# Kernel optimization log

Hardware: AMD Instinct MI355X
Metric: run time of the kernel (lower is better)

The kernel has to match this reference:

```python
"""Two layers of a chunk-causal hybrid streaming-encoder trunk (Hymba-style parallel head groups).

Each layer: RMSNorm -> one combined input projection whose columns are split between
  (A) an HGRN2 gated linear recurrence group (8 heads, 128x128 state, chunkwise form) and
  (B) an S5 diagonal complex state-space group (64 channel groups of 16, 64-dim state each,
      zero-order hold, associative scan, GELU + GLU),
with per-group output normalisation, concatenation over head groups and one output projection;
then RMSNorm -> gated MLP with a causal depthwise convolution (width 3) on the gate branch.
16 learned meta tokens are prepended before layer 0 and dropped at the end; final RMSNorm.

Inputs : x (BATCH, SEQ, D_MODEL) float32 plus learned parameters (see setup_inputs).
Output : (BATCH, SEQ, D_MODEL).
"""
import math
import jax, jax.numpy as jnp
from jax import lax

D_MODEL = 2048
BATCH = 16
SEQ = 2048
DEPTH = 2

CHUNK = 64
N_META = 16
META_PAD = (-N_META) % CHUNK
D_HG = D_MODEL // 2
HG_HEADS = 8
HG_DK = D_HG // HG_HEADS
D_S5 = D_MODEL - D_HG
S5_GROUP = 16
S5_GROUPS = D_S5 // S5_GROUP
S5_STATE = 64
D_IN = 4 * D_HG + D_S5
D_FF = 5632
CONV_W = 3
EPS = 1e-6
F_FLOOR = 1e-6
DT_MIN = 1e-3
DT_MAX = 1e-1


def rmsnorm(x, g):
    xf = x.astype(jnp.float32)
    y = xf * lax.rsqrt(jnp.mean(xf * xf, axis=-1, keepdims=True) + EPS)
    return (y * g.astype(jnp.float32)).astype(x.dtype)


def hgrn2_mixer(q, f_logit, i, g_out, lb, gain):
    """HGRN2: S_t = diag(f_t) S_{t-1} + (1 - f_t) i_t^T, o_t = S_t^T q_t, computed chunkwise.
    q, f_logit, i, g_out: (B, L, D_HG); lb: (D_HG,) lower bound; gain: (D_HG,)."""
    f32 = jnp.float32
    b_sz, seq_len, _ = q.shape
    z = f_logit.astype(f32)
    lb = lb.astype(f32)
    f = lb + (1.0 - lb) * jax.nn.sigmoid(z)
    log_f = jnp.log(jnp.maximum(f, F_FLOOR))
    k = (1.0 - lb) * jax.nn.sigmoid(-z)
    qf = jax.nn.silu(q.astype(f32))
    v = i.astype(f32)
    lp = seq_len + META_PAD
    n_chunks = lp // CHUNK

    def to_chunks(t):
        t = jnp.pad(t, ((0, 0), (META_PAD, 0), (0, 0)))
        return t.reshape(b_sz, n_chunks, CHUNK, HG_HEADS, HG_DK).transpose(1, 0, 3, 2, 4)

    causal = jnp.tril(jnp.ones((CHUNK, CHUNK), dtype=bool))[:, :, None]

    def step(state, inp):
        qc, kc, vc, gc = inp
        b = jnp.cumsum(gc, axis=2)
        b_last = b[:, :, -1:, :]
        o_inter = jnp.einsum('bhtd,bhde->bhte', qc * jnp.exp(b), state)
        diff = b[:, :, :, None, :] - b[:, :, None, :, :]
        decay = jnp.exp(jnp.where(causal, diff, -jnp.inf))
        scores = jnp.einsum('bhtd,bhsd,bhtsd->bhts', qc, kc, decay)
        o_intra = jnp.einsum('bhts,bhse->bhte', scores, vc)
        new_state = (jnp.exp(b_last[:, :, 0, :])[..., None] * state
                     + jnp.einsum('bhsd,bhse->bhde', kc * jnp.exp(b_last - b), vc))
        return new_state, o_inter + o_intra

    s0 = jnp.zeros((b_sz, HG_HEADS, HG_DK, HG_DK), f32)
    _, o = lax.scan(step, s0, (to_chunks(qf), to_chunks(k), to_chunks(v), to_chunks(log_f)))
    o = o.transpose(1, 0, 3, 2, 4).reshape(b_sz, lp, HG_HEADS, HG_DK)[:, META_PAD:]
    o = o * lax.rsqrt(jnp.mean(o * o, axis=-1, keepdims=True) + EPS) * gain.astype(f32).reshape(HG_HEADS, HG_DK)
    return o.reshape(b_sz, seq_len, D_HG) * jax.nn.silu(g_out.astype(f32))


def _complex_scan_combine(e1, e2):
    a1r, a1i, b1r, b1i = e1
    a2r, a2i, b2r, b2i = e2
    ar = a2r * a1r - a2i * a1i
    ai = a2r * a1i + a2i * a1r
    a2r_, a2i_ = a2r[:, None], a2i[:, None]
    br = a2r_ * b1r - a2i_ * b1i + b2r
    bi = a2r_ * b1i + a2i_ * b1r + b2i
    return (ar, ai, br, bi)


def s5_mixer(u, lam_re, lam_im, log_step, b_re, b_im, c_re, c_im, d_skip, w_glu, b_glu, gain):
    """S5 MIMO diagonal SSM per group of 16 channels, ZOH discretisation, associative scan.
    u: (B, L, D_S5). Returns (B, L, D_S5)."""
    f32 = jnp.float32
    b_sz, seq_len, _ = u.shape
    uf = u.astype(f32)
    ug = uf.reshape(b_sz, seq_len, S5_GROUPS, S5_GROUP)
    a_re = jnp.minimum(lam_re.astype(f32), -1e-4)
    a_im = lam_im.astype(f32)
    dt = jnp.exp(log_step.astype(f32))[:, None]
    mag = jnp.exp(a_re * dt)
    ab_re = mag * jnp.cos(a_im * dt)
    ab_im = mag * jnp.sin(a_im * dt)
    den = a_re * a_re + a_im * a_im
    x_re, x_im = ab_re - 1.0, ab_im
    z_re = (x_re * a_re + x_im * a_im) / den
    z_im = (x_im * a_re - x_re * a_im) / den
    br, bi = b_re.astype(f32), b_im.astype(f32)
    bb_re = z_re[..., None] * br - z_im[..., None] * bi
    bb_im = z_re[..., None] * bi + z_im[..., None] * br
    bu_re = jnp.einsum('blgh,gph->lbgp', ug, bb_re)
    bu_im = jnp.einsum('blgh,gph->lbgp', ug, bb_im)
    a_seq_re = jnp.broadcast_to(ab_re[None], (seq_len, S5_GROUPS, S5_STATE))
    a_seq_im = jnp.broadcast_to(ab_im[None], (seq_len, S5_GROUPS, S5_STATE))
    _, _, st_re, st_im = lax.associative_scan(_complex_scan_combine, (a_seq_re, a_seq_im, bu_re, bu_im), axis=0)
    y = (jnp.einsum('lbgp,ghp->blgh', st_re, c_re.astype(f32))
         - jnp.einsum('lbgp,ghp->blgh', st_im, c_im.astype(f32)))
    y = y.reshape(b_sz, seq_len, D_S5) + d_skip.astype(f32) * uf
    y = jax.nn.gelu(y)
    y = y * jax.nn.sigmoid(y @ w_glu.astype(f32) + b_glu.astype(f32))
    return rmsnorm(y, gain)


def conv_ffn(h, w_gate, w_up, conv_w, conv_b, w_down):
    """Gated MLP with a causal depthwise convolution (width 3) between up-projection and activation."""
    a = h @ w_gate
    seq_len = a.shape[1]
    ap = jnp.pad(a, ((0, 0), (CONV_W - 1, 0), (0, 0)))
    conv = conv_b
    for j in range(CONV_W):
        conv = conv + conv_w[j] * ap[:, j:j + seq_len]
    return (jax.nn.silu(conv) * (h @ w_up)) @ w_down


def setup_inputs(seed: int = 0) -> dict:
    key = jax.random.key(seed)
    ks = jax.random.split(key, 32)
    f32 = jnp.float32

    def nrm(k, shape, s):
        return s * jax.random.normal(k, shape, f32)

    lam_im0 = jnp.pi * jnp.arange(S5_STATE, dtype=f32)
    return {
        "x": nrm(ks[0], (BATCH, SEQ, D_MODEL), 1.0),
        "meta_tokens": nrm(ks[1], (N_META, D_MODEL), 1.0),
        "lb_logits": nrm(ks[2], (DEPTH, D_HG), 0.1),
        "norm_mix": 1.0 + nrm(ks[3], (DEPTH, D_MODEL), 0.01),
        "w_in": nrm(ks[4], (DEPTH, D_MODEL, D_IN), D_MODEL ** -0.5),
        "hg_norm": 1.0 + nrm(ks[5], (DEPTH, D_HG), 0.01),
        "s5_lambda_re": -0.5 + nrm(ks[6], (DEPTH, S5_GROUPS, S5_STATE), 0.01),
        "s5_lambda_im": lam_im0 + nrm(ks[7], (DEPTH, S5_GROUPS, S5_STATE), 0.01),
        "s5_log_step": jax.random.uniform(ks[8], (DEPTH, S5_GROUPS), f32, math.log(DT_MIN), math.log(DT_MAX)),
        "s5_b_re": nrm(ks[9], (DEPTH, S5_GROUPS, S5_STATE, S5_GROUP), (2 * S5_GROUP) ** -0.5),
        "s5_b_im": nrm(ks[10], (DEPTH, S5_GROUPS, S5_STATE, S5_GROUP), (2 * S5_GROUP) ** -0.5),
        "s5_c_re": nrm(ks[11], (DEPTH, S5_GROUPS, S5_GROUP, S5_STATE), S5_STATE ** -0.5),
        "s5_c_im": nrm(ks[12], (DEPTH, S5_GROUPS, S5_GROUP, S5_STATE), S5_STATE ** -0.5),
        "s5_d": nrm(ks[13], (DEPTH, D_S5), 0.5),
        "w_glu": nrm(ks[14], (DEPTH, D_S5, D_S5), D_S5 ** -0.5),
        "b_glu": nrm(ks[15], (DEPTH, D_S5), 0.01),
        "s5_norm": 1.0 + nrm(ks[16], (DEPTH, D_S5), 0.01),
        "w_out": nrm(ks[17], (DEPTH, D_HG + D_S5, D_MODEL), (D_HG + D_S5) ** -0.5),
        "norm_ffn": 1.0 + nrm(ks[18], (DEPTH, D_MODEL), 0.01),
        "w_ffn_gate": nrm(ks[19], (DEPTH, D_MODEL, D_FF), D_MODEL ** -0.5),
        "w_ffn_up": nrm(ks[20], (DEPTH, D_MODEL, D_FF), D_MODEL ** -0.5),
        "ffn_conv_w": nrm(ks[21], (DEPTH, CONV_W, D_FF), CONV_W ** -0.5),
        "ffn_conv_b": nrm(ks[22], (DEPTH, D_FF), 0.01),
        "w_ffn_down": nrm(ks[23], (DEPTH, D_FF, D_MODEL), D_FF ** -0.5),
        "final_norm": 1.0 + nrm(ks[24], (D_MODEL,), 0.01),
    }


def reference(x, meta_tokens, lb_logits, norm_mix, w_in, hg_norm, s5_lambda_re, s5_lambda_im,
              s5_log_step, s5_b_re, s5_b_im, s5_c_re, s5_c_im, s5_d, w_glu, b_glu, s5_norm,
              w_out, norm_ffn, w_ffn_gate, w_ffn_up, ffn_conv_w, ffn_conv_b, w_ffn_down, final_norm):
    b_sz = x.shape[0]
    meta = jnp.broadcast_to(meta_tokens.astype(x.dtype)[None], (b_sz, N_META, D_MODEL))
    h = jnp.concatenate([meta, x], axis=1)
    sm = jax.nn.softmax(lb_logits.astype(jnp.float32), axis=0)
    lb_all = jnp.cumsum(sm, axis=0) - sm[0:1]
    for l in range(DEPTH):
        xn = rmsnorm(h, norm_mix[l])
        proj = xn @ w_in[l]
        q, f_logit, i_in, g_out, u = jnp.split(proj, [D_HG, 2 * D_HG, 3 * D_HG, 4 * D_HG], axis=-1)
        o_hg = hgrn2_mixer(q, f_logit, i_in, g_out, lb_all[l], hg_norm[l])
        o_s5 = s5_mixer(u, s5_lambda_re[l], s5_lambda_im[l], s5_log_step[l], s5_b_re[l], s5_b_im[l],
                        s5_c_re[l], s5_c_im[l], s5_d[l], w_glu[l], b_glu[l], s5_norm[l])
        mix = jnp.concatenate([o_hg, o_s5.astype(jnp.float32)], axis=-1).astype(h.dtype)
        h = h + mix @ w_out[l]
        h = h + conv_ffn(rmsnorm(h, norm_ffn[l]), w_ffn_gate[l], w_ffn_up[l], ffn_conv_w[l],
                         ffn_conv_b[l], w_ffn_down[l])
    return rmsnorm(h[:, N_META:], final_norm)
```

## Files before the change

### kernel.hip

```cpp
#include <hip/hip_runtime.h>
#include <hip/hip_cooperative_groups.h>
#include <cstdio>
#include <cstdint>
namespace cg = cooperative_groups;
namespace pg8 {
#define PG8_LAS __attribute__((address_space(3)))
typedef unsigned short bf16_t;
typedef short bf16x8 __attribute__((ext_vector_type(8)));
typedef float f32x4 __attribute__((ext_vector_type(4)));
typedef unsigned u32x4 __attribute__((ext_vector_type(4)));
constexpr int BM = 256, BK = 64, HALF = 128, HTB = HALF * BK * 2  , STAGE_BYTES = 8 * HTB, NXCD = 8, WGM = 8;

__host__ __device__ __forceinline__ int lds_byte(int r, int c) { const int st = (r >> 4) * 2 + (c >> 5), rr = r & 15, cc = c & 31, ob = rr * 64 + cc * 2; return st * 1024 + (ob ^ (((ob >> 9) & 1) << 5)); }
__host__ __device__ __forceinline__ void stage_rc(int b, int& R, int& C) { const int st = b / 1024, sb = b % 1024, swz = sb ^ (((sb >> 9) & 1) << 5); R = (st >> 1) * 16 + swz / 64; C = (st & 1) * 32 + (swz % 64) / 2; }
__host__ __device__ __forceinline__ int perm32(int rho) { const int n = rho >> 4, i = rho & 15; return 8 * (i >> 2) + 4 * n + (i & 3); }

struct Unit { int pm, pn; };
struct Gemm { const bf16_t* A; const bf16_t* Bt; int M, N, K; };

struct StaticOrder {
    int nM, nN, nwg, G, c;
    __host__ __device__ void init(int M, int N, int G_, int c_) { nM = M / BM; nN = N / BM; nwg = nM * nN; G = G_; c = c_; }
    __host__ __device__ bool next(int i, Unit& u) const {
        const long L = (long)i * G + c; if (L >= nwg) return false;
// ... 2 lines not shown
        u.pm = fm + ((wgid % nig) % gsz); u.pn = (wgid % nig) / gsz; return true;
    }
    __device__ __forceinline__ void a_ready(const Unit&) const {}
    __device__ __forceinline__ void done(const Unit&) const {}
};

__device__ __forceinline__ unsigned cvt_pk_bf16(float lo, float hi) { unsigned r; asm volatile("v_cvt_pk_bf16_f32 %0, %1, %2" : "=v"(r) : "v"(lo), "v"(hi)); return r; }
__device__ __forceinline__ float bf_lo(unsigned w) { return __uint_as_float(w << 16); }
__device__ __forceinline__ float bf_hi(unsigned w) { return __uint_as_float(w & 0xffff0000u); }
__device__ __forceinline__ float sigmoid_f(float x) { return __builtin_amdgcn_rcpf(1.0f + __expf(-x)); }
__device__ __forceinline__ float silu_f(float x) { return x * sigmoid_f(x); }
constexpr int MMAIN_ROWS = 32768;
constexpr float NORM_EPS = 1e-6f;

struct EpiIn {
    static constexpr bool PERM = true, AFTER_DRAIN = false;
    const float* rs; const float* lb;
    bf16_t* Q; bf16_t* Kb; float* LF; bf16_t* V; bf16_t* GS; bf16_t* U;
    static __device__ __forceinline__ void fgate(float z, float lbv, float& kk, float& lf) {
        z = fminf(fmaxf(z, -30.f), 30.f); const float e = __expf(-z), sg = __builtin_amdgcn_rcpf(1.0f + e);
        const float f = lbv + (1.0f - lbv) * sg; lf = __logf(fmaxf(f, 1e-6f)); kk = (1.0f - lbv) * (e * sg); }
    __device__ __forceinline__ void operator()(const f32x4 (&acc)[2][2][4][2], const Unit& u, int wr, int wc, int fr, int fq) const {
        const int seg = u.pn >> 2, colt = (u.pn & 3) * BM;
        const int row0 = u.pm * BM + wr * 64 + fr, col0 = colt + wc * 32 + 8 * fq;
        bf16_t* dst = seg == 0 ? Q : (seg == 1 ? Kb : (seg == 2 ? V : (seg == 3 ? GS : U)));
        float rstd8[2][4]; f32x4 lbv[2][2];
#pragma unroll
        for (int ai = 0; ai < 2; ++ai)
#pragma unroll
            for (int m = 0; m < 4; ++m) rstd8[ai][m] = rs[row0 + ai * HALF + m * 16];
#pragma unroll
// ... 20 lines not shown
                        FG(v1, l1, k1, f1, 0) FG(v1, l1, k1, f1, 1) FG(v1, l1, k1, f1, 2) FG(v1, l1, k1, f1, 3)
#undef FG
                        *(f32x4*)(LF + off) = f0; *(f32x4*)(LF + off + 4) = f1;
                        v0 = k0; v1 = k1;
                    } else if (seg == 0 || seg == 3) {
                        v0 = (f32x4){silu_f(v0[0]), silu_f(v0[1]), silu_f(v0[2]), silu_f(v0[3])}; v1 = (f32x4){silu_f(v1[0]), silu_f(v1[1]), silu_f(v1[2]), silu_f(v1[3])};
                    }
                    u32x4 w; w.x = cvt_pk_bf16(v0[0], v0[1]); w.y = cvt_pk_bf16(v0[2], v0[3]); w.z = cvt_pk_bf16(v1[0], v1[1]); w.w = cvt_pk_bf16(v1[2], v1[3]);
                    *(u32x4*)(dst + off) = w;
                }
            }
    }
};

struct EpiGlu {
    static constexpr bool PERM = true, AFTER_DRAIN = false;
    const bf16_t* Y; const float* bias; bf16_t* MIX; float* rs5;
    __device__ __forceinline__ void operator()(const f32x4 (&acc)[2][2][4][2], const Unit& u, int wr, int wc, int fr, int fq) const {
        const int row0 = u.pm * BM + wr * 64 + fr, col0 = u.pn * BM + wc * 32 + 8 * fq;
        f32x4 bsv[2][2];
#pragma unroll
        for (int bj = 0; bj < 2; ++bj) { bsv[bj][0] = *(const f32x4*)(bias + col0 + bj * HALF); bsv[bj][1] = *(const f32x4*)(bias + col0 + bj * HALF + 4); }
#pragma unroll
        for (int ai = 0; ai < 2; ++ai) {
            u32x4 ywv[4][2];
#pragma unroll
            for (int m = 0; m < 4; ++m)
#pragma unroll
                for (int bj = 0; bj < 2; ++bj) ywv[m][bj] = *(const u32x4*)(Y + (size_t)(row0 + ai * HALF + m * 16) * 1024 + col0 + bj * HALF);
#pragma unroll
            for (int m = 0; m < 4; ++m) {
// ... 5 lines not shown
                    const u32x4 yw = ywv[m][bj];
                    float y[8] = {bf_lo(yw.x), bf_hi(yw.x), bf_lo(yw.y), bf_hi(yw.y), bf_lo(yw.z), bf_hi(yw.z), bf_lo(yw.w), bf_hi(yw.w)};
                    float o[8];
#pragma unroll
                    for (int j = 0; j < 8; ++j) { const float z = (j < 4 ? acc[ai][bj][m][0][j] + b0[j] : acc[ai][bj][m][1][j - 4] + b1[j - 4]); o[j] = y[j] * sigmoid_f(z); ss += o[j] * o[j]; }
                    u32x4 w; w.x = cvt_pk_bf16(o[0], o[1]); w.y = cvt_pk_bf16(o[2], o[3]); w.z = cvt_pk_bf16(o[4], o[5]); w.w = cvt_pk_bf16(o[6], o[7]);
                    *(u32x4*)(MIX + (size_t)row * 2048 + 1024 + c) = w;
                }
                ss += __shfl_xor(ss, 16); ss += __shfl_xor(ss, 32);
                if (fq == 0) atomicAdd(rs5 + row, ss);
            }
        }
    }
};

struct EpiRes {
    static constexpr bool PERM = false, AFTER_DRAIN = false;
    float* hout; bf16_t* HB; float* rsn;
    __device__ __forceinline__ void operator()(const f32x4 (&acc)[2][2][4][2], const Unit& u, int wr, int wc, int fr, int fq) const {
        typedef unsigned u32x2 __attribute__((ext_vector_type(2)));
        const int row00 = u.pm * BM + wr * 64 + fr, col0 = u.pn * BM + wc * 32 + 4 * fq;
        u32x2 hv[2][2][2];
#pragma unroll
        for (int bj = 0; bj < 2; ++bj)
#pragma unroll
            for (int n = 0; n < 2; ++n) hv[0][bj][n] = *(const u32x2*)(HB + (size_t)row00 * 2048 + col0 + bj * HALF + n * 16);
#pragma unroll
        for (int gi = 0; gi < 8; ++gi) {
            const int ai = gi >> 2, m = gi & 3;
            const int row = row00 + ai * HALF + m * 16; float ss = 0.f;
            if (gi < 7) { const int rown = row00 + ((gi + 1) >> 2) * HALF + ((gi + 1) & 3) * 16;
#pragma unroll
                for (int bj = 0; bj < 2; ++bj)
#pragma unroll
                    for (int n = 0; n < 2; ++n) hv[(gi + 1) & 1][bj][n] = *(const u32x2*)(HB + (size_t)rown * 2048 + col0 + bj * HALF + n * 16); }
#pragma unroll
            for (int bj = 0; bj < 2; ++bj)
#pragma unroll
                for (int n = 0; n < 2; ++n) {
                    const int c = col0 + bj * HALF + n * 16; const u32x2 hw = hv[gi & 1][bj][n];
                    const f32x4 o = (f32x4){bf_lo(hw.x), bf_hi(hw.x), bf_lo(hw.y), bf_hi(hw.y)} + acc[ai][bj][m][n];
                    if (hout) *(f32x4*)(hout + (size_t)row * 2048 + c) = o;
                    ss += (o[0] * o[0] + o[1] * o[1]) + (o[2] * o[2] + o[3] * o[3]);
                    u32x2 w; w.x = cvt_pk_bf16(o[0], o[1]); w.y = cvt_pk_bf16(o[2], o[3]);
                    if (!hout) *(u32x2*)(HB + (size_t)row * 2048 + c) = w;
                }
            ss += __shfl_xor(ss, 16); ss += __shfl_xor(ss, 32);
            if (fq == 0) atomicAdd(rsn + row, ss);
        }
    }
};

template <int N> __device__ __forceinline__ float dpp_shr(float v) { return __builtin_bit_cast(float, __builtin_amdgcn_update_dpp(0, __builtin_bit_cast(int, v), 0x110 + N, 0xf, 0xf, true)); }
template <int N> __device__ __forceinline__ float dpp_shl(float v) { return __builtin_bit_cast(float, __builtin_amdgcn_update_dpp(0, __builtin_bit_cast(int, v), 0x100 + N, 0xf, 0xf, true)); }
struct EpiGU {
    static constexpr bool PERM = true, AFTER_DRAIN = false;
    const float* rs; bf16_t* Hd; const float* cw; const float* cb; float* sideA; float* sideU; float* metaA;
    __device__ __forceinline__ void operator()(const f32x4 (&acc)[2][2][4][2], const Unit& u, int wr, int wc, int fr, int fq) const {
        const int lane = threadIdx.x & 63;
        const int f0 = u.pn * HALF + wc * 32 + 8 * fq;
        float rstd8[2][4]; f32x4 cwv[2][4];
#pragma unroll
        for (int ai = 0; ai < 2; ++ai)
#pragma unroll
            for (int m = 0; m < 4; ++m) rstd8[ai][m] = rs[u.pm * BM + ai * HALF + wr * 64 + fr + m * 16];
#pragma unroll
        for (int n = 0; n < 2; ++n) { const int f = f0 + 4 * n; cwv[n][0] = *(const f32x4*)(cw + f); cwv[n][1] = *(const f32x4*)(cw + 5632 + f); cwv[n][2] = *(const f32x4*)(cw + 2 * 5632 + f); cwv[n][3] = *(const f32x4*)(cb + f); }
#pragma unroll
        for (int ai = 0; ai < 2; ++ai) {
            const int seg = u.pm * 4 + ai * 2 + wr, rowb = u.pm * BM + ai * HALF + wr * 64 + fr;
            float rstd[4];
// ... 79 lines not shown
    } else {
        PG8_STAGE(PG8_SB(0, 0), cB, voffB); PG8_STAGE(PG8_SA(0, 0), cA, voffA); PG8_STAGE(PG8_SB(0, 1), cB + hstep, voffB); PG8_STAGE(PG8_SA(0, 1), cA + hstep, voffA);
        if (wr == 1) PG8_BAR;
        PG8_WAIT_V(4); PG8_BAR;
        PG8_STAGE(PG8_SB(1, 0), cB + kstep, voffB); PG8_STAGE(PG8_SA(1, 0), cA + kstep, voffA); PG8_STAGE(PG8_SB(1, 1), cB + hstep + kstep, voffB);
        PG8_WAIT_V(6); PG8_BAR;
    }
    for (;;) {
        const bool has_next = S.next(ui + 1, nxt);
        const char* nA = has_next ? (const char*)g.A + (size_t)nxt.pm * tstep : cA; const char* nB = has_next ? (const char*)g.Bt + (size_t)nxt.pn * tstep : cB;
        for (int t = 0; t < nt; t += 2) {
            const bool last = (t == nt - 2);
            const char* a1 = cA + (size_t)(t + 1) * kstep;
            const char* a2 = last ? nA : cA + (size_t)(t + 2) * kstep; const char* b2 = last ? nB : cB + (size_t)(t + 2) * kstep;
            const char* a3 = a2 + kstep; const char* b3 = b2 + kstep;
            if (last && has_next) S.a_ready(nxt);
            if constexpr (SP2) {
            PG8_LDB(B0, 0, 0); PG8_LDB(B1, 0, 1); PG8_SCHED; PG8_LDA(At, 0, 0); PG8_STAGE(PG8_SA(1, 1), a1 + hstep, voffA);
            PG8_WAIT_V(8); PG8_WAIT_L(0); PG8_BAR; PG8_MMA(0, 0, At, B0); PG8_MMA(0, 1, At, B1); PG8_BAR; PG8_SCHED;
            PG8_LDA(At, 0, 1); PG8_STAGE(PG8_SB(0, 0), b2, voffB); PG8_STAGE(PG8_SB(0, 1), b2 + hstep, voffB); PG8_STAGE(PG8_SA(0, 0), a2, voffA);
            PG8_WAIT_V(8); PG8_WAIT_L(0); PG8_BAR; PG8_MMA(1, 0, At, B0); PG8_MMA(1, 1, At, B1); PG8_BAR; PG8_SCHED;
            PG8_LDB(B0, 1, 0); PG8_LDB(B1, 1, 1); PG8_SCHED; PG8_LDA(At, 1, 0); PG8_STAGE(PG8_SA(0, 1), a2 + hstep, voffA);
            PG8_WAIT_V(8); PG8_WAIT_L(0); PG8_BAR; PG8_MMA(0, 0, At, B0); PG8_MMA(0, 1, At, B1); PG8_BAR; PG8_SCHED;
            PG8_LDA(At, 1, 1); PG8_STAGE(PG8_SB(1, 0), b3, voffB); PG8_STAGE(PG8_SB(1, 1), b3 + hstep, voffB); PG8_STAGE(PG8_SA(1, 0), a3, voffA);
            PG8_WAIT_V(8); PG8_WAIT_L(0); PG8_BAR; PG8_MMA(1, 0, At, B0); PG8_MMA(1, 1, At, B1); PG8_BAR; PG8_SCHED;
            } else {
            PG8_LDB(B0, 0, 0); PG8_SCHED; PG8_LDA(At, 0, 0); PG8_STAGE(PG8_SA(1, 1), a1 + hstep, voffA);
            PG8_WAIT_L(8); PG8_BAR; PG8_WAIT_L(0); PG8_MMA(0, 0, At, B0); PG8_BAR; PG8_SCHED;
            PG8_LDB(B1, 0, 1); PG8_STAGE(PG8_SB(0, 0), b2, voffB);
            PG8_BAR; PG8_WAIT_L(0); PG8_MMA(0, 1, At, B1); PG8_BAR;
// ... 111 lines not shown
    LDS_WAIT(); asm volatile("" ::: "memory");
}

__device__ __forceinline__ void p0_prologue(const Args& a, LAS unsigned char* lds) {
    int tid = threadIdx.x; asm volatile("" : "+v"(tid));
    const int lane = tid & 63, wave = tid >> 6;
    const int gw = blockIdx.x * NWAVES + wave, NGW = gridDim.x * NWAVES;
    unsigned char* ws = a.ws;
    LAS float* scr = (LAS float*)(lds + wave * 16640);
    constexpr int I_IN = 32 * 80, I_GLU = 16 * 16, I_OUT = 32 * 32, I_G = 32 * 88, I_DN = 88 * 32, PER_L = I_IN + I_GLU + I_OUT + 2 * I_G + I_DN;
    for (int it = gw; it < DEPTH * PER_L; it += NGW) {
        const int l = it / PER_L; int r = it % PER_L;
        unsigned char* wl = ws + WS_W + (size_t)l * W_LAYER;
        if (r < I_IN) { transpose_item(a.in[4] + (size_t)l * DM * DIN, DM, DIN, (bf16*)(wl + W_IN), 64 * (r % 80), a.in[3] + l * DM, scr, 64 * (r / 80), 64 * (r % 80), lane); continue; } r -= I_IN;
        if (r < I_GLU) { transpose_item(a.in[14] + (size_t)l * DS5 * DS5, DS5, DS5, (bf16*)(wl + W_GLU), 64 * (r % 16), nullptr, scr, 64 * (r / 16), 64 * (r % 16), lane); continue; } r -= I_GLU;
        if (r < I_OUT) { transpose_item(a.in[17] + (size_t)l * DM * DM, DM, DM, (bf16*)(wl + W_OUT), 64 * (r % 32), nullptr, scr, 64 * (r / 32), 64 * (r % 32), lane); continue; } r -= I_OUT;
        if (r < 2 * I_G) { const int up = r >= I_G; if (up) r -= I_G; const int n0 = 64 * (r % 88), drow0 = 256 * (n0 / 128) + (n0 % 128) + (up ? 128 : 0);
            transpose_item(a.in[up ? 20 : 19] + (size_t)l * DM * DFF, DM, DFF, (bf16*)(wl + W_GU), drow0, a.in[18] + l * DM, scr, 64 * (r / 88), n0, lane); continue; } r -= 2 * I_G;
        transpose_item(a.in[23] + (size_t)l * DFF * DM, DFF, DM, (bf16*)(wl + W_DN), 64 * (r % 32), nullptr, scr, 64 * (r / 32), 64 * (r % 32), lane);
    }
    float* rs0 = (float*)(ws + WS_CTL); bf16* HB = (bf16*)(ws + WS_HB);
    for (int m = gw; m < MPAD; m += NGW) {
        const float* src = m < MMAIN ? a.in[0] + (size_t)m * DM : (m < MMAIN + NMETA ? a.in[1] + (size_t)(m - MMAIN) * DM : nullptr);
        f32x4 v[8]; float ss = 0.f;
#pragma unroll
        for (int j = 0; j < 8; ++j) { v[j] = src ? *(const f32x4*)(src + 4 * lane + 256 * j) : (f32x4){0.f, 0.f, 0.f, 0.f}; ss += (v[j][0] * v[j][0] + v[j][1] * v[j][1]) + (v[j][2] * v[j][2] + v[j][3] * v[j][3]); }
        ss = wave_sum(ss);
#pragma unroll
        for (int j = 0; j < 8; ++j) { v2u w; w.x = pk2(v[j][0], v[j][1]); w.y = pk2(v[j][2], v[j][3]); *(v2u*)(HB + (size_t)m * DM + 4 * lane + 256 * j) = w;
}
        if (lane == 0) rs0[m] = ss;
// ... 57 lines not shown
    for (int r = 0; r < 4; ++r) p[r] = (4 * fq + r <= fr) ? accP[r] : 0.f;
    const bf16x8 pa = as_frag(cvtpk(p[0], p[1]), cvtpk(p[2], p[3]), 0u, 0u);
    const v2u vt2 = *(const LAS v2u*)(VT + (e0 + fr) * 16 + 4 * fq); const bf16x8 vb = as_frag(vt2.x, vt2.y, 0u, 0u);
#pragma unroll
    for (int ks = 0; ks < 4; ++ks) {
        const bf16x8 sb = as_frag(cvtpk(S[2 * ks][0], S[2 * ks][1]), cvtpk(S[2 * ks][2], S[2 * ks][3]), cvtpk(S[2 * ks + 1][0], S[2 * ks + 1][1]), cvtpk(S[2 * ks + 1][2], S[2 * ks + 1][3]));
        const v2u alo = *(const LAS v2u*)(QA + fr * 136 + 32 * ks + 4 * fq), ahi = *(const LAS v2u*)(QA + fr * 136 + 32 * ks + 16 + 4 * fq);
        accO = __builtin_amdgcn_mfma_f32_16x16x32_bf16(as_frag(alo.x, alo.y, ahi.x, ahi.y), sb, accO, 0, 0, 0); }
    accO = __builtin_amdgcn_mfma_f32_16x16x32_bf16(pa, vb, accO, 0, 0, 0);
#pragma unroll
    for (int T = 0; T < 8; ++T) { const f32x4 dc = *(const LAS f32x4*)(DEC + 16 * T + 4 * fq); S[T] = S[T] * dc;
        const v2u kk = *(const LAS v2u*)(KBT + (16 * T + fr) * 16 + 4 * fq);
        S[T] = __builtin_amdgcn_mfma_f32_16x16x32_bf16(as_frag(kk.x, kk.y, 0u, 0u), vb, S[T], 0, 0, 0); }
    f32x4 sq = accO * accO;
#pragma unroll
    for (int r = 0; r < 4; ++r) { float s = sq[r];
        s += __builtin_bit_cast(float, __builtin_amdgcn_update_dpp(0, __builtin_bit_cast(int, s), 0x128, 0xf, 0xf, false));
        s += __builtin_bit_cast(float, __builtin_amdgcn_update_dpp(0, __builtin_bit_cast(int, s), 0x124, 0xf, 0xf, false));
        s += __builtin_bit_cast(float, __builtin_amdgcn_update_dpp(0, __builtin_bit_cast(int, s), 0x122, 0xf, 0xf, false));
        s += __builtin_bit_cast(float, __builtin_amdgcn_update_dpp(0, __builtin_bit_cast(int, s), 0x121, 0xf, 0xf, false));
        sq[r] = s; }
    if (fr == 0) *(LAS f32x4*)(SS + w * 16 + 4 * fq) = sq;
    return accO;
}
__device__ __forceinline__ void hgrn2_item(LAS unsigned char* lds, const int tid, int b, int h, const bf16* Q, const bf16* Kb, const float* LF, const bf16* V, const bf16* GS, bf16* MIX, const float* gain) {
    const int lane = tid & 63, w = __builtin_amdgcn_readfirstlane(tid >> 6), fr = lane & 15, fq = lane >> 4, e0 = 16 * w;
    const int d = tid & 127, tq = __builtin_amdgcn_readfirstlane(tid >> 7);
    const int gt = tid >> 5, gd = (tid & 31) * 4, bt = (tid & 255) >> 4, bd = (tid & 15) * 8;
    const bool lowhalf = tid < 256;
    const bf16* src0 = lowhalf ? Q : Kb; const int raw0off = lowhalf ? 8192 : 12288;
    f32x4 rg; v4u r0, r1 = {0u, 0u, 0u, 0u};
    f32x4 S[8];
#pragma unroll
    for (int T = 0; T < 8; ++T) S[T] = (f32x4){0.f, 0.f, 0.f, 0.f};
    const float gn = gain[h * 128 + e0 + fr];
#define HG_ROW0(c) ((c) == 0 ? META0 : b * SEQ + 16 * ((c) - 1))
// ... 77 lines not shown
            const float nxr = ar * xr - ai * xi + bur, nxi = ar * xi + ai * xr + bui; xr = nxr; xi = nxi;
            Xs[t * 136 + p] = (bf16)f2bf(xr); Xs[t * 136 + 64 + p] = (bf16)f2bf(xi);
        }
        LDS_WAIT(); asm volatile("" ::: "memory");
        f32x4 acc = {0.f, 0.f, 0.f, 0.f};
#pragma unroll
        for (int ks = 0; ks < 4; ++ks) { const bf16x8 af = *(const LAS bf16x8*)(Xs + fr * 136 + 32 * ks + 8 * fq); acc = __builtin_amdgcn_mfma_f32_16x16x32_bf16(af, cf[ks], acc, 0, 0, 0); }
#pragma unroll
        for (int r = 0; r < 4; ++r) { const int t = 4 * fq + r; const float uu = Us[t * 16 + fr]; float y = acc[r] + dv * uu;
            const float in = 1.5957691216f * (y + 0.044715f * y * y * y); y = y * __builtin_amdgcn_rcpf(1.0f + __expf(-in));
            if (c > 0 || b == 0) YO[(size_t)(row0 + t) * 1024 + g * 16 + fr] = (bf16)f2bf(y); }
        LDS_WAIT(); asm volatile("" ::: "memory");
    }
}

__device__ __forceinline__ f32x4 meta_kloop(const bf16* W, const bf16* X, int K, int wave, int fr, int fq) {
    f32x4 acc = {0.f, 0.f, 0.f, 0.f};
    const bf16* wp = W + (size_t)fr * K + 8 * fq; const bf16* xp = X + (size_t)fr * K + 8 * fq;
    const int nks = K >> 5;
#pragma unroll 4
    for (int ks = wave; ks < nks; ks += 8) { const bf16x8 a = *(const bf16x8*)(wp + 32 * ks), b = *(const bf16x8*)(xp + 32 * ks); acc = __builtin_amdgcn_mfma_f32_16x16x32_bf16(a, b, acc, 0, 0, 0); }
    return acc;
}
__device__ __forceinline__ f32x4 meta_reduce(LAS float* red, f32x4 acc, int wave, int lane) {
    *(LAS f32x4*)(red + (wave * 64 + lane) * 4) = acc;
    __syncthreads();
    f32x4 s = {0.f, 0.f, 0.f, 0.f};
    if (wave == 0) {
#pragma unroll
        for (int w = 0; w < 8; ++w) s += *(const LAS f32x4*)(red + (w * 64 + lane) * 4);
    }
    __syncthreads();
    return s;
}
struct MetaP { const bf16* W; const bf16* X; int N, K; const float* rs; const float* lb; bf16* Q; bf16* Kb; float* LF; bf16* V; bf16* GS; bf16* U;
               const bf16* Y; const float* bias; bf16* MIX; float* rsacc; float* hmeta; bf16* HB; bf16* Hd; const float* cw; const float* cb; float* metaA; };
template <int MODE> __device__ __forceinline__ void meta_gemm(LAS unsigned char* lds, const MetaP& P) {
    int tid = threadIdx.x; asm volatile("" : "+v"(tid));
    const int lane = tid & 63, wave = __builtin_amdgcn_readfirstlane(tid >> 6), fr = lane & 15, fq = lane >> 4;
    LAS float* red = (LAS float*)lds; LAS float* red2 = red + 2048;
    const int ntiles = (MODE == 3 ? DFF : P.N) / 16, row = META0 + fr;
    for (int nt = blockIdx.x; nt < ntiles; nt += gridDim.x) {
        const int n0 = 16 * nt;
        if (MODE == 3) {
            const int grow = 256 * (n0 >> 7) + (n0 & 127);
            f32x4 ag = meta_kloop(P.W + (size_t)grow * P.K, P.X, P.K, wave, fr, fq), au = meta_kloop(P.W + (size_t)(grow + 128) * P.K, P.X, P.K, wave, fr, fq);
            ag = meta_reduce(red, ag, wave, lane); au = meta_reduce(red2, au, wave, lane);
            if (wave == 0) {
                const float rstd = rsqrtf(P.rs[row] * (1.0f / 2048.0f) + EPS); const int f = n0 + 4 * fq;
                const f32x4 a = ag * rstd, up = au * rstd;
                f32x4 p1, p2;
#pragma unroll
                for (int r = 0; r < 4; ++r) { const float s1 = __shfl(a[r], (lane - 1) & 63), s2 = __shfl(a[r], (lane - 2) & 63); p1[r] = fr >= 1 ? s1 : 0.f; p2[r] = fr >= 2 ? s2 : 0.f; }
                const f32x4 w0 = *(const f32x4*)(P.cw + f), w1 = *(const f32x4*)(P.cw + DFF + f), w2 = *(const f32x4*)(P.cw + 2 * DFF + f), bb = *(const f32x4*)(P.cb + f);
                const f32x4 cv = bb + w0 * p2 + w1 * p1 + w2 * a;
                v2u w; w.x = cvtpk(pg8::silu_f(cv[0]) * up[0], pg8::silu_f(cv[1]) * up[1]); w.y = cvtpk(pg8::silu_f(cv[2]) * up[2], pg8::silu_f(cv[3]) * up[3]);
                *(v2u*)(P.Hd + (size_t)row * DFF + f) = w;
                if (fr >= 14) *(f32x4*)(P.metaA + (size_t)(fr - 14) * DFF + f) = a;
            }
        } else {
            f32x4 acc = meta_kloop(P.W + (size_t)n0 * P.K, P.X, P.K, wave, fr, fq);
            acc = meta_reduce(red, acc, wave, lane);
            if (wave == 0) {
                if (MODE == 0) {
                    const int seg = n0 >> 10, c = (n0 & 1023) + 4 * fq; const size_t off = (size_t)row * 1024 + c;
                    const float rstd = rsqrtf(P.rs[row] * (1.0f / 2048.0f) + EPS);
                    f32x4 v = acc * rstd;
                    if (seg == 1) { const f32x4 l = *(const f32x4*)(P.lb + c); f32x4 kk, lf; float tk, tf;
                        pg8::EpiIn::fgate(v[0], l[0], tk, tf); kk[0] = tk; lf[0] = tf; pg8::EpiIn::fgate(v[1], l[1], tk, tf); kk[1] = tk; lf[1] = tf;
                        pg8::EpiIn::fgate(v[2], l[2], tk, tf); kk[2] = tk; lf[2] = tf; pg8::EpiIn::fgate(v[3], l[3], tk, tf); kk[3] = tk; lf[3] = tf;
                        *(f32x4*)(P.LF + off) = lf; v = kk; }
                    else if (seg == 0 || seg == 3) v = (f32x4){pg8::silu_f(v[0]), pg8::silu_f(v[1]), pg8::silu_f(v[2]), pg8::silu_f(v[3])};
                    bf16* dst = seg == 0 ? P.Q : (seg == 1 ? P.Kb : (seg == 2 ? P.V : (seg == 3 ? P.GS : P.U)));
                    v2u w; w.x = cvtpk(v[0], v[1]); w.y = cvtpk(v[2], v[3]); *(v2u*)(dst + off) = w;
                } else if (MODE == 1) {
                    const int c = n0 + 4 * fq; const v2u yw = *(const v2u*)(P.Y + (size_t)row * 1024 + c); const f32x4 b4 = *(const f32x4*)(P.bias + c);
                    const f32x4 y = {bflo(yw.x), bfhi(yw.x), bflo(yw.y), bfhi(yw.y)}; f32x4 o;
// ... 133 lines not shown
            else { const int idx = (it - 128) * 8 + wave;
                for (int r2 = 0; r2 < REP_S5; ++r2) s5_item(lds + wave * 14336, idx >> 6, idx & 63, lane, (const bf16*)(ws + WS_U), (bf16*)(ws + WS_Y), (const float*)(ws + WS_S5A) + L * 64 * 64 * 2, (const float*)(ws + WS_S5B) + (size_t)L * 64 * 64 * 32,
                        args.in[11] + (size_t)L * 64 * 16 * 64, args.in[12] + (size_t)L * 64 * 16 * 64, args.in[13] + L * DS5);
                __syncthreads(); }
        }
    }
    SEAM(P + 1);
    if (IN(P + 2) && PH_ON(2)) {
        unsigned char* wl = ws + WS_W + (size_t)L * W_LAYER; float* RS = (float*)(ws + WS_CTL);
        { MetaP mp{}; mp.W = (const bf16*)(wl + W_GLU); mp.X = (const bf16*)(ws + WS_Y) + (size_t)META0 * DS5; mp.N = DS5; mp.K = DS5; mp.Y = (const bf16*)(ws + WS_Y); mp.bias = args.in[15] + L * DS5; mp.MIX = (bf16*)(ws + WS_MIX); mp.rsacc = RS + (5 + L) * RS_STRIDE; meta_gemm<1>(lds, mp); }
        pg8::Gemm g{(const bf16*)(ws + WS_Y), (const bf16*)(wl + W_GLU), MMAIN, DS5, DS5}; pg8::StaticOrder S; S.init(MMAIN, DS5, G, (int)blockIdx.x);
        pg8::EpiGlu E{(const bf16*)(ws + WS_Y), args.in[15] + L * DS5, (bf16*)(ws + WS_MIX), RS + (5 + L) * RS_STRIDE};
        pg8::gemm_phase<pg8::EpiGlu, pg8::StaticOrder, true, true>(lds, g, S, E);
    }
    SEAM(P + 2);
    if (IN(P + 3) && PH_ON(3)) {
        int tid = threadIdx.x; asm volatile("" : "+v"(tid));
        const int lane = tid & 63, wave = tid >> 6;
        const int gw = blockIdx.x * NWAVES + wave, NGW = G * NWAVES; const float* rs = (const float*)(ws + WS_CTL) + (5 + L) * RS_STRIDE; const float* gn = args.in[16] + L * DS5; bf16* MIX = (bf16*)(ws + WS_MIX);
        for (int m = gw; m < MMAIN + NMETA; m += NGW) {
            const float rstd = rsqrtf(rs[m] * (1.0f / 1024.0f) + EPS);
#pragma unroll
            for (int j = 0; j < 2; ++j) { bf16* p = MIX + (size_t)m * 2048 + 1024 + 8 * lane + 512 * j; const v4u w = *(const v4u*)p;
                const f32x4 g0 = *(const f32x4*)(gn + 8 * lane + 512 * j), g1 = *(const f32x4*)(gn + 8 * lane + 512 * j + 4);
                v4u o; o.x = pk2(bflo(w.x) * rstd * g0[0], bfhi(w.x) * rstd * g0[1]); o.y = pk2(bflo(w.y) * rstd * g0[2], bfhi(w.y) * rstd * g0[3]);
                o.z = pk2(bflo(w.z) * rstd * g1[0], bfhi(w.z) * rstd * g1[1]); o.w = pk2(bflo(w.w) * rstd * g1[2], bfhi(w.w) * rstd * g1[3]); *(v4u*)p = o; }
        }
    }
    SEAM(P + 3);
    if (IN(P + 4) && PH_ON(4)) {
        unsigned char* wl = ws + WS_W + (size_t)L * W_LAYER; float* RS = (float*)(ws + WS_CTL);
        { MetaP mp{}; mp.W = (const bf16*)(wl + W_OUT); mp.X = (const bf16*)(ws + WS_MIX) + (size_t)META0 * DM; mp.N = DM; mp.K = DM; mp.rsacc = RS + (2 * L + 1) * RS_STRIDE; mp.hmeta = (float*)(ws + WS_HMETA); mp.HB = (bf16*)(ws + WS_HB); meta_gemm<2>(lds, mp); }
        pg8::Gemm g{(const bf16*)(ws + WS_MIX), (const bf16*)(wl + W_OUT), MMAIN, DM, DM}; pg8::StaticOrder S; S.init(MMAIN, DM, G, (int)blockIdx.x);
        pg8::EpiRes E{nullptr, (bf16*)(ws + WS_HB), RS + (2 * L + 1) * RS_STRIDE};
        pg8::gemm_phase<pg8::EpiRes, pg8::StaticOrder, true, true>(lds, g, S, E);
    }
    SEAM(P + 4);
    if (IN(P + 5) && PH_ON(5)) {
        unsigned char* wl = ws + WS_W + (size_t)L * W_LAYER; float* RS = (float*)(ws + WS_CTL);
        { MetaP mp{}; mp.W = (const bf16*)(wl + W_GU); mp.X = (const bf16*)(ws + WS_HB) + (size_t)META0 * DM; mp.N = 2 * DFF; mp.K = DM; mp.rs = RS + (2 * L + 1) * RS_STRIDE; mp.Hd = (bf16*)(ws + WS_HID); mp.cw = args.in[21] + (size_t)L * 3 * DFF; mp.cb = args.in[22] + L * DFF; mp.metaA = (float*)(ws + WS_METAA); meta_gemm<3>(lds, mp); }
        pg8::Gemm g{(const bf16*)(ws + WS_HB), (const bf16*)(wl + W_GU), MMAIN, 2 * DFF, DM}; pg8::StaticOrder S; S.init(MMAIN, 2 * DFF, G, (int)blockIdx.x);
        pg8::EpiGU E{RS + (2 * L + 1) * RS_STRIDE, (bf16*)(ws + WS_HID), args.in[21] + (size_t)L * 3 * DFF, args.in[22] + L * DFF, (float*)(ws + WS_SIDEA), (float*)(ws + WS_SIDEU), (float*)(ws + WS_METAA)};
        for (int rep = 0; rep < REP_P5; ++rep) pg8::gemm_phase<pg8::EpiGU, pg8::StaticOrder, true, true>(lds, g, S, E);
    }
    SEAM(P + 5);
    if (IN(P + 6) && PH_ON(6)) {
        int tid = threadIdx.x; asm volatile("" : "+v"(tid));
        const float* cw = args.in[21] + (size_t)L * 3 * DFF; const float* cb = args.in[22] + L * DFF;
        const float* sideA = (const float*)(ws + WS_SIDEA); const float* sideU = (const float*)(ws + WS_SIDEU); const float* metaA = (const float*)(ws + WS_METAA); bf16* HID = (bf16*)(ws + WS_HID);
        const int gt = blockIdx.x * NTHREADS + tid, NGT = G * NTHREADS; constexpr int F4 = DFF / 4;
// ... 4 lines not shown
            if ((seg & 31) == 0) { h0 = *(const f32x4*)(metaA + f); h1 = *(const f32x4*)(metaA + DFF + f); }
            else { h0 = *(const f32x4*)(sideA + (size_t)((seg - 1) * 4 + 2) * DFF + f); h1 = *(const f32x4*)(sideA + (size_t)((seg - 1) * 4 + 3) * DFF + f); }
            const f32x4 cur = r ? a1 : a0, p1 = r ? a0 : h1, p2 = r ? h1 : h0;
            const f32x4 w0 = *(const f32x4*)(cw + f), w1 = *(const f32x4*)(cw + DFF + f), w2 = *(const f32x4*)(cw + 2 * DFF + f), bb = *(const f32x4*)(cb + f);
            const f32x4 up = *(const f32x4*)(sideU + (size_t)(seg * 2 + r) * DFF + f);
            const f32x4 cv = bb + w0 * p2 + w1 * p1 + w2 * cur;
            v2u w; w.x = pk2(pg8::silu_f(cv[0]) * up[0], pg8::silu_f(cv[1]) * up[1]); w.y = pk2(pg8::silu_f(cv[2]) * up[2], pg8::silu_f(cv[3]) * up[3]);
            *(v2u*)(HID + (size_t)(seg * 64 + r) * DFF + f) = w;
        }
    }
    SEAM(P + 6);
    if (IN(P + 7) && PH_ON(7)) {
        unsigned char* wl = ws + WS_W + (size_t)L * W_LAYER; float* RS = (float*)(ws + WS_CTL);
        { MetaP mp{}; mp.W = (const bf16*)(wl + W_DN); mp.X = (const bf16*)(ws + WS_HID) + (size_t)META0 * DFF; mp.N = DM; mp.K = DFF; mp.rsacc = RS + (2 * L + 2) * RS_STRIDE; mp.hmeta = (float*)(ws + WS_HMETA); mp.HB = (bf16*)(ws + WS_HB); meta_gemm<2>(lds, mp); }
        pg8::Gemm g{(const bf16*)(ws + WS_HID), (const bf16*)(wl + W_DN), MMAIN, DM, DFF}; pg8::StaticOrder S; S.init(MMAIN, DM, G, (int)blockIdx.x);
        pg8::EpiRes E{L == DEPTH - 1 ? args.out : nullptr, (bf16*)(ws + WS_HB), RS + (2 * L + 2) * RS_STRIDE};
        pg8::gemm_phase<pg8::EpiRes, pg8::StaticOrder, true, true>(lds, g, S, E);
    }
    SEAM(P + 7);
}

__global__ void __launch_bounds__(NTHREADS) fwd_kernel(Args args) {
    extern __shared__ __attribute__((aligned(16))) unsigned char lds_raw[];
    LAS unsigned char* lds = (LAS unsigned char*)lds_raw;
    const int lo = args.ph_lo, hi = args.ph_hi;
    volatile LAS unsigned* xst = (volatile LAS unsigned*)(lds + LDS_BYTES - 64);
    if (threadIdx.x < 2) xst[threadIdx.x] = 0u;
    __syncthreads();
    const XcdBarrier xbar = xcd_barrier_post((unsigned*)(args.ws + WS_CTL + WS_BAR_OFF), xst);
    if (IN(0) && PH_ON(100)) { for (int rep = 0; rep < REP_P0; ++rep) p0_prologue(args, lds); }
    SEAM(0);
    layer_phases<0>(args, lds, lo, hi, xbar);
// ... 41 lines not shown
```

Measured before the change: 7.215 ms.

## Fold S5 group norm into output projection via weight gain and mid-K row scaling

Removes the standalone S5 normalisation phase, which re-read and re-wrote the S5 half of MIX, along with its grid barrier. The s5_norm gain is folded into the W_out rows for the S5 columns during weight transpose. The per-row rstd is applied inside the out-projection GEMM: at the K midpoint the accumulator is multiplied by the inverse rstd, and the epilogue then multiplies everything by rstd, so only the S5 half ends up scaled. The meta-token path splits its K loop the same way. A DPP row reduction is also replaced by shfl_xor, and the extra in-loop scaling may add register pressure and instructions to the GEMM main loop.

```diff
diff --git a/kernel.hip b/kernel.hip
--- a/kernel.hip
+++ b/kernel.hip
@@ -40,7 +40,7 @@
 constexpr float NORM_EPS = 1e-6f;
 
 struct EpiIn {
-    static constexpr bool PERM = true, AFTER_DRAIN = false;
+    static constexpr bool PERM = true, AFTER_DRAIN = false, MIDK = false;
     const float* rs; const float* lb;
     bf16_t* Q; bf16_t* Kb; float* LF; bf16_t* V; bf16_t* GS; bf16_t* U;
     static __device__ __forceinline__ void fgate(float z, float lbv, float& kk, float& lf) {
@@ -91,7 +91,7 @@
 };
 
 struct EpiGlu {
-    static constexpr bool PERM = true, AFTER_DRAIN = false;
+    static constexpr bool PERM = true, AFTER_DRAIN = false, MIDK = false;
     const bf16_t* Y; const float* bias; bf16_t* MIX; float* rs5;
     __device__ __forceinline__ void operator()(const f32x4 (&acc)[2][2][4][2], const Unit& u, int wr, int wc, int fr, int fq) const {
         const int row0 = u.pm * BM + wr * 64 + fr, col0 = u.pn * BM + wc * 32 + 8 * fq;
@@ -127,17 +127,38 @@
     }
 };
 
-struct EpiRes {
-    static constexpr bool PERM = false, AFTER_DRAIN = false;
-    float* hout; bf16_t* HB; float* rsn;
+template <bool MIDS> struct EpiResT {
+    static constexpr bool PERM = false, AFTER_DRAIN = false, MIDK = MIDS;
+    float* hout; bf16_t* HB; float* rsn; const float* rs5;
+    __device__ __forceinline__ void mid(f32x4 (&acc)[2][2][4][2], const Unit& u, int wr, int fr) const {
+        const int row00 = u.pm * BM + wr * 64 + fr;
+        float ri[2][4];
+#pragma unroll
+        for (int ai = 0; ai < 2; ++ai)
+#pragma unroll
+            for (int m = 0; m < 4; ++m) ri[ai][m] = rs5[row00 + ai * HALF + m * 16];
+#pragma unroll
+        for (int ai = 0; ai < 2; ++ai)
+#pragma unroll
+            for (int m = 0; m < 4; ++m) { const float rinv = sqrtf(ri[ai][m] * (1.0f / 1024.0f) + NORM_EPS);
+#pragma unroll
+                for (int bj = 0; bj < 2; ++bj)
+#pragma unroll
+                    for (int n = 0; n < 2; ++n) acc[ai][bj][m][n] = acc[ai][bj][m][n] * rinv; }
+    }
     __device__ __forceinline__ void operator()(const f32x4 (&acc)[2][2][4][2], const Unit& u, int wr, int wc, int fr, int fq) const {
         typedef unsigned u32x2 __attribute__((ext_vector_type(2)));
         const int row00 = u.pm * BM + wr * 64 + fr, col0 = u.pn * BM + wc * 32 + 4 * fq;
+        float rr[8];
+#pragma unroll
+        for (int gi = 0; gi < 8; ++gi) rr[gi] = MIDS ? rs5[row00 + (gi >> 2) * HALF + (gi & 3) * 16] : 0.f;
         u32x2 hv[2][2][2];
 #pragma unroll
         for (int bj = 0; bj < 2; ++bj)
 #pragma unroll
             for (int n = 0; n < 2; ++n) hv[0][bj][n] = *(const u32x2*)(HB + (size_t)row00 * 2048 + col0 + bj * HALF + n * 16);
+#pragma unroll
+        for (int gi = 0; gi < 8; ++gi) rr[gi] = MIDS ? rsqrtf(rr[gi] * (1.0f / 1024.0f) + NORM_EPS) : 1.0f;
 #pragma unroll
         for (int gi = 0; gi < 8; ++gi) {
             const int ai = gi >> 2, m = gi & 3;
@@ -152,7 +173,8 @@
 #pragma unroll
                 for (int n = 0; n < 2; ++n) {
                     const int c = col0 + bj * HALF + n * 16; const u32x2 hw = hv[gi & 1][bj][n];
-                    const f32x4 o = (f32x4){bf_lo(hw.x), bf_hi(hw.x), bf_lo(hw.y), bf_hi(hw.y)} + acc[ai][bj][m][n];
+                    const f32x4 a = MIDS ? acc[ai][bj][m][n] * rr[gi] : acc[ai][bj][m][n];
+                    const f32x4 o = (f32x4){bf_lo(hw.x), bf_hi(hw.x), bf_lo(hw.y), bf_hi(hw.y)} + a;
                     if (hout) *(f32x4*)(hout + (size_t)row * 2048 + c) = o;
                     ss += (o[0] * o[0] + o[1] * o[1]) + (o[2] * o[2] + o[3] * o[3]);
                     u32x2 w; w.x = cvt_pk_bf16(o[0], o[1]); w.y = cvt_pk_bf16(o[2], o[3]);
@@ -167,7 +189,7 @@
 template <int N> __device__ __forceinline__ float dpp_shr(float v) { return __builtin_bit_cast(float, __builtin_amdgcn_update_dpp(0, __builtin_bit_cast(int, v), 0x110 + N, 0xf, 0xf, true)); }
 template <int N> __device__ __forceinline__ float dpp_shl(float v) { return __builtin_bit_cast(float, __builtin_amdgcn_update_dpp(0, __builtin_bit_cast(int, v), 0x100 + N, 0xf, 0xf, true)); }
 struct EpiGU {
-    static constexpr bool PERM = true, AFTER_DRAIN = false;
+    static constexpr bool PERM = true, AFTER_DRAIN = false, MIDK = false;
     const float* rs; bf16_t* Hd; const float* cw; const float* cb; float* sideA; float* sideU; float* metaA;
     __device__ __forceinline__ void operator()(const f32x4 (&acc)[2][2][4][2], const Unit& u, int wr, int wc, int fr, int fq) const {
         const int lane = threadIdx.x & 63;
@@ -277,6 +299,7 @@
             const char* a1 = cA + (size_t)(t + 1) * kstep;
             const char* a2 = last ? nA : cA + (size_t)(t + 2) * kstep; const char* b2 = last ? nB : cB + (size_t)(t + 2) * kstep;
             const char* a3 = a2 + kstep; const char* b3 = b2 + kstep;
+            if constexpr (Epi::MIDK) { if (t == (nt >> 1)) E.mid(acc, cur, wr, fr); }
             if (last && has_next) S.a_ready(nxt);
             if constexpr (SP2) {
             PG8_LDB(B0, 0, 0); PG8_LDB(B1, 0, 1); PG8_SCHED; PG8_LDA(At, 0, 0); PG8_STAGE(PG8_SA(1, 1), a1 + hstep, voffA);
@@ -418,7 +441,8 @@
         unsigned char* wl = ws + WS_W + (size_t)l * W_LAYER;
         if (r < I_IN) { transpose_item(a.in[4] + (size_t)l * DM * DIN, DM, DIN, (bf16*)(wl + W_IN), 64 * (r % 80), a.in[3] + l * DM, scr, 64 * (r / 80), 64 * (r % 80), lane); continue; } r -= I_IN;
         if (r < I_GLU) { transpose_item(a.in[14] + (size_t)l * DS5 * DS5, DS5, DS5, (bf16*)(wl + W_GLU), 64 * (r % 16), nullptr, scr, 64 * (r / 16), 64 * (r % 16), lane); continue; } r -= I_GLU;
-        if (r < I_OUT) { transpose_item(a.in[17] + (size_t)l * DM * DM, DM, DM, (bf16*)(wl + W_OUT), 64 * (r % 32), nullptr, scr, 64 * (r / 32), 64 * (r % 32), lane); continue; } r -= I_OUT;
+        if (r < I_OUT) { const int k0 = 64 * (r / 32);
+            transpose_item(a.in[17] + (size_t)l * DM * DM, DM, DM, (bf16*)(wl + W_OUT), 64 * (r % 32), k0 >= DHG ? a.in[16] + l * DS5 - DHG : nullptr, scr, k0, 64 * (r % 32), lane); continue; } r -= I_OUT;
         if (r < 2 * I_G) { const int up = r >= I_G; if (up) r -= I_G; const int n0 = 64 * (r % 88), drow0 = 256 * (n0 / 128) + (n0 % 128) + (up ? 128 : 0);
             transpose_item(a.in[up ? 20 : 19] + (size_t)l * DM * DFF, DM, DFF, (bf16*)(wl + W_GU), drow0, a.in[18] + l * DM, scr, 64 * (r / 88), n0, lane); continue; } r -= 2 * I_G;
         transpose_item(a.in[23] + (size_t)l * DFF * DM, DFF, DM, (bf16*)(wl + W_DN), 64 * (r % 32), nullptr, scr, 64 * (r / 32), 64 * (r % 32), lane);
@@ -506,12 +530,7 @@
         S[T] = __builtin_amdgcn_mfma_f32_16x16x32_bf16(as_frag(kk.x, kk.y, 0u, 0u), vb, S[T], 0, 0, 0); }
     f32x4 sq = accO * accO;
 #pragma unroll
-    for (int r = 0; r < 4; ++r) { float s = sq[r];
-        s += __builtin_bit_cast(float, __builtin_amdgcn_update_dpp(0, __builtin_bit_cast(int, s), 0x128, 0xf, 0xf, false));
-        s += __builtin_bit_cast(float, __builtin_amdgcn_update_dpp(0, __builtin_bit_cast(int, s), 0x124, 0xf, 0xf, false));
-        s += __builtin_bit_cast(float, __builtin_amdgcn_update_dpp(0, __builtin_bit_cast(int, s), 0x122, 0xf, 0xf, false));
-        s += __builtin_bit_cast(float, __builtin_amdgcn_update_dpp(0, __builtin_bit_cast(int, s), 0x121, 0xf, 0xf, false));
-        sq[r] = s; }
+    for (int x = 1; x < 16; x <<= 1) { sq[0] += __shfl_xor(sq[0], x); sq[1] += __shfl_xor(sq[1], x); sq[2] += __shfl_xor(sq[2], x); sq[3] += __shfl_xor(sq[3], x); }
     if (fr == 0) *(LAS f32x4*)(SS + w * 16 + 4 * fq) = sq;
     return accO;
 }
@@ -619,12 +638,12 @@
     }
 }
 
-__device__ __forceinline__ f32x4 meta_kloop(const bf16* W, const bf16* X, int K, int wave, int fr, int fq) {
+__device__ __forceinline__ f32x4 meta_kloop(const bf16* W, const bf16* X, int K, int wave, int fr, int fq, int ks0 = 0, int ks1 = -1) {
     f32x4 acc = {0.f, 0.f, 0.f, 0.f};
     const bf16* wp = W + (size_t)fr * K + 8 * fq; const bf16* xp = X + (size_t)fr * K + 8 * fq;
-    const int nks = K >> 5;
+    const int nks = ks1 < 0 ? (K >> 5) : ks1;
 #pragma unroll 4
-    for (int ks = wave; ks < nks; ks += 8) { const bf16x8 a = *(const bf16x8*)(wp + 32 * ks), b = *(const bf16x8*)(xp + 32 * ks); acc = __builtin_amdgcn_mfma_f32_16x16x32_bf16(a, b, acc, 0, 0, 0); }
+    for (int ks = ks0 + wave; ks < nks; ks += 8) { const bf16x8 a = *(const bf16x8*)(wp + 32 * ks), b = *(const bf16x8*)(xp + 32 * ks); acc = __builtin_amdgcn_mfma_f32_16x16x32_bf16(a, b, acc, 0, 0, 0); }
     return acc;
 }
 __device__ __forceinline__ f32x4 meta_reduce(LAS float* red, f32x4 acc, int wave, int lane) {
@@ -639,7 +658,7 @@
     return s;
 }
 struct MetaP { const bf16* W; const bf16* X; int N, K; const float* rs; const float* lb; bf16* Q; bf16* Kb; float* LF; bf16* V; bf16* GS; bf16* U;
-               const bf16* Y; const float* bias; bf16* MIX; float* rsacc; float* hmeta; bf16* HB; bf16* Hd; const float* cw; const float* cb; float* metaA; };
+               const bf16* Y; const float* bias; bf16* MIX; float* rsacc; const float* rs5; float* hmeta; bf16* HB; bf16* Hd; const float* cw; const float* cb; float* metaA; };
 template <int MODE> __device__ __forceinline__ void meta_gemm(LAS unsigned char* lds, const MetaP& P) {
     int tid = threadIdx.x; asm volatile("" : "+v"(tid));
     const int lane = tid & 63, wave = __builtin_amdgcn_readfirstlane(tid >> 6), fr = lane & 15, fq = lane >> 4;
@@ -664,8 +683,14 @@
                 if (fr >= 14) *(f32x4*)(P.metaA + (size_t)(fr - 14) * DFF + f) = a;
             }
         } else {
-            f32x4 acc = meta_kloop(P.W + (size_t)n0 * P.K, P.X, P.K, wave, fr, fq);
-            acc = meta_reduce(red, acc, wave, lane);
+            f32x4 acc;
+            if (MODE == 2 && P.rs5) {
+                f32x4 a0 = meta_kloop(P.W + (size_t)n0 * P.K, P.X, P.K, wave, fr, fq, 0, P.K >> 6), a1 = meta_kloop(P.W + (size_t)n0 * P.K, P.X, P.K, wave, fr, fq, P.K >> 6, P.K >> 5);
+                a0 = meta_reduce(red, a0, wave, lane); a1 = meta_reduce(red2, a1, wave, lane);
+                acc = a0 + a1 * rsqrtf(P.rs5[row] * (1.0f / 1024.0f) + EPS);
+            } else {
+                acc = meta_kloop(P.W + (size_t)n0 * P.K, P.X, P.K, wave, fr, fq);
+                acc = meta_reduce(red, acc, wave, lane); }
             if (wave == 0) {
                 if (MODE == 0) {
                     const int seg = n0 >> 10, c = (n0 & 1023) + 4 * fq; const size_t off = (size_t)row * 1024 + c;
@@ -829,26 +854,12 @@
         pg8::gemm_phase<pg8::EpiGlu, pg8::StaticOrder, true, true>(lds, g, S, E);
     }
     SEAM(P + 2);
-    if (IN(P + 3) && PH_ON(3)) {
-        int tid = threadIdx.x; asm volatile("" : "+v"(tid));
-        const int lane = tid & 63, wave = tid >> 6;
-        const int gw = blockIdx.x * NWAVES + wave, NGW = G * NWAVES; const float* rs = (const float*)(ws + WS_CTL) + (5 + L) * RS_STRIDE; const float* gn = args.in[16] + L * DS5; bf16* MIX = (bf16*)(ws + WS_MIX);
-        for (int m = gw; m < MMAIN + NMETA; m += NGW) {
-            const float rstd = rsqrtf(rs[m] * (1.0f / 1024.0f) + EPS);
-#pragma unroll
-            for (int j = 0; j < 2; ++j) { bf16* p = MIX + (size_t)m * 2048 + 1024 + 8 * lane + 512 * j; const v4u w = *(const v4u*)p;
-                const f32x4 g0 = *(const f32x4*)(gn + 8 * lane + 512 * j), g1 = *(const f32x4*)(gn + 8 * lane + 512 * j + 4);
-                v4u o; o.x = pk2(bflo(w.x) * rstd * g0[0], bfhi(w.x) * rstd * g0[1]); o.y = pk2(bflo(w.y) * rstd * g0[2], bfhi(w.y) * rstd * g0[3]);
-                o.z = pk2(bflo(w.z) * rstd * g1[0], bfhi(w.z) * rstd * g1[1]); o.w = pk2(bflo(w.w) * rstd * g1[2], bfhi(w.w) * rstd * g1[3]); *(v4u*)p = o; }
-        }
-    }
-    SEAM(P + 3);
     if (IN(P + 4) && PH_ON(4)) {
         unsigned char* wl = ws + WS_W + (size_t)L * W_LAYER; float* RS = (float*)(ws + WS_CTL);
-        { MetaP mp{}; mp.W = (const bf16*)(wl + W_OUT); mp.X = (const bf16*)(ws + WS_MIX) + (size_t)META0 * DM; mp.N = DM; mp.K = DM; mp.rsacc = RS + (2 * L + 1) * RS_STRIDE; mp.hmeta = (float*)(ws + WS_HMETA); mp.HB = (bf16*)(ws + WS_HB); meta_gemm<2>(lds, mp); }
+        { MetaP mp{}; mp.W = (const bf16*)(wl + W_OUT); mp.X = (const bf16*)(ws + WS_MIX) + (size_t)META0 * DM; mp.N = DM; mp.K = DM; mp.rsacc = RS + (2 * L + 1) * RS_STRIDE; mp.rs5 = RS + (5 + L) * RS_STRIDE; mp.hmeta = (float*)(ws + WS_HMETA); mp.HB = (bf16*)(ws + WS_HB); meta_gemm<2>(lds, mp); }
         pg8::Gemm g{(const bf16*)(ws + WS_MIX), (const bf16*)(wl + W_OUT), MMAIN, DM, DM}; pg8::StaticOrder S; S.init(MMAIN, DM, G, (int)blockIdx.x);
-        pg8::EpiRes E{nullptr, (bf16*)(ws + WS_HB), RS + (2 * L + 1) * RS_STRIDE};
-        pg8::gemm_phase<pg8::EpiRes, pg8::StaticOrder, true, true>(lds, g, S, E);
+        pg8::EpiResT<true> E{nullptr, (bf16*)(ws + WS_HB), RS + (2 * L + 1) * RS_STRIDE, RS + (5 + L) * RS_STRIDE};
+        pg8::gemm_phase<pg8::EpiResT<true>, pg8::StaticOrder, true, true>(lds, g, S, E);
     }
     SEAM(P + 4);
     if (IN(P + 5) && PH_ON(5)) {
@@ -883,8 +894,8 @@
         unsigned char* wl = ws + WS_W + (size_t)L * W_LAYER; float* RS = (float*)(ws + WS_CTL);
         { MetaP mp{}; mp.W = (const bf16*)(wl + W_DN); mp.X = (const bf16*)(ws + WS_HID) + (size_t)META0 * DFF; mp.N = DM; mp.K = DFF; mp.rsacc = RS + (2 * L + 2) * RS_STRIDE; mp.hmeta = (float*)(ws + WS_HMETA); mp.HB = (bf16*)(ws + WS_HB); meta_gemm<2>(lds, mp); }
         pg8::Gemm g{(const bf16*)(ws + WS_HID), (const bf16*)(wl + W_DN), MMAIN, DM, DFF}; pg8::StaticOrder S; S.init(MMAIN, DM, G, (int)blockIdx.x);
-        pg8::EpiRes E{L == DEPTH - 1 ? args.out : nullptr, (bf16*)(ws + WS_HB), RS + (2 * L + 2) * RS_STRIDE};
-        pg8::gemm_phase<pg8::EpiRes, pg8::StaticOrder, true, true>(lds, g, S, E);
+        pg8::EpiResT<false> E{L == DEPTH - 1 ? args.out : nullptr, (bf16*)(ws + WS_HB), RS + (2 * L + 2) * RS_STRIDE, nullptr};
+        pg8::gemm_phase<pg8::EpiResT<false>, pg8::StaticOrder, true, true>(lds, g, S, E);
     }
     SEAM(P + 7);
 }
```

Result: no change. 7.147 ms (-0.9%).
